# Kernel optimization log

Measured on AMD Instinct MI355X. Metric: run time of the kernel, lower is better.

The kernel has to match this reference:

```python
"""Two layers of a hybrid decoder trunk with parallel gated token mixers.

Input  x: (BATCH, SEQ, D_MODEL) float32.  Output: (BATCH, SEQ, D_MODEL).
N_META learned meta tokens are prepended (positions 0..15), flow through every
layer, and are dropped from the output. Per layer (sandwich RMSNorm):
  h = h + RMSNorm_post(W_out( sum_b sigmoid(gate_b(x)) * W_b(mixer_b(x)) )),  x = RMSNorm_pre(h)
  mixers: A = HGRN2 gated linear recurrence with state expansion (chunked),
          B = GLA linear attention with low-rank forget gate (chunked),
          C = differential softmax attention with ALiBi (128-query blocks).
  h = h + RMSNorm_post(ConvGLU-FFN(RMSNorm_pre(h)))  (causal depthwise conv, width 3).
"""
import math
import jax, jax.numpy as jnp
from jax import lax
import numpy as np

D_MODEL = 1024
BATCH = 2
SEQ = 8192
DEPTH = 2

N_META = 16
CHUNK = 16
Q_BLOCK = 128
BRANCH_WIDTH = D_MODEL // 2
HGRN_HEADS = 4
HGRN_EXPAND = 128
HGRN_FDIM = HGRN_HEADS * HGRN_EXPAND
HGRN_DV = BRANCH_WIDTH // HGRN_HEADS
GLA_HEADS = 4
GLA_DK = 64
GLA_DV = BRANCH_WIDTH // GLA_HEADS
GLA_GATE_RANK = 16
GLA_GATE_NORMALIZER = 16.0
DIFF_HEADS = 4
DIFF_DH = 64
DIFF_DV = BRANCH_WIDTH // DIFF_HEADS
D_FF = 2816
CONV_WIDTH = 3
EPS = 1e-6
MASK_VALUE = -1e30

IN_SPLITS = (HGRN_FDIM, HGRN_FDIM, BRANCH_WIDTH, BRANCH_WIDTH,
             GLA_HEADS * GLA_DK, GLA_HEADS * GLA_DK, BRANCH_WIDTH, BRANCH_WIDTH, GLA_GATE_RANK,
             DIFF_HEADS * 2 * DIFF_DH, DIFF_HEADS * 2 * DIFF_DH, BRANCH_WIDTH,
             D_MODEL, D_MODEL, D_MODEL)
D_IN = sum(IN_SPLITS)


def rms_norm(x, w):
    xf = x.astype(jnp.float32)
    y = xf * lax.rsqrt(jnp.mean(xf * xf, axis=-1, keepdims=True) + EPS)
    return (y * w.astype(jnp.float32)).astype(x.dtype)


def to_heads(t, n_heads):
    b, l, _ = t.shape
    return t.reshape(b, l, n_heads, -1).transpose(0, 2, 1, 3)


def from_heads(t):
    b, h, l, d = t.shape
    return t.transpose(0, 2, 1, 3).reshape(b, l, h * d)


def chunk_gated_linear_recurrence(q, k, v, g):
    """S_t = diag(exp(g_t)) S_{t-1} + k_t v_t^T,  o_t = S_t^T q_t  (chunkwise form).
    q, k, g: (B,H,L,dk); v: (B,H,L,dv); g = log decay <= 0. Returns (B,H,L,dv)."""
    b, h, l, dk = q.shape
    dv = v.shape[-1]
    n = l // CHUNK
    qf = q.astype(jnp.float32).reshape(b, h, n, CHUNK, dk)
    kf = k.astype(jnp.float32).reshape(b, h, n, CHUNK, dk)
    vf = v.astype(jnp.float32).reshape(b, h, n, CHUNK, dv)
    gc = jnp.cumsum(g.astype(jnp.float32).reshape(b, h, n, CHUNK, dk), axis=3)
    ref = gc[:, :, :, CHUNK // 2 - 1:CHUNK // 2]
    a = jnp.einsum('bhnid,bhnjd->bhnij', qf * jnp.exp(gc - ref), kf * jnp.exp(ref - gc))
    causal = jnp.tril(jnp.ones((CHUNK, CHUNK), dtype=bool))
    o_intra = jnp.einsum('bhnij,bhnjv->bhniv', jnp.where(causal, a, 0.0), vf)
    g_last = gc[:, :, :, -1]
    q_s = qf * jnp.exp(gc)
    k_s = kf * jnp.exp(g_last[:, :, :, None] - gc)

    def step(state, inp):
        q_n, k_n, v_n, gl_n = inp
        o_n = jnp.einsum('bhid,bhdv->bhiv', q_n, state)
        state = jnp.exp(gl_n)[..., None] * state + jnp.einsum('bhjd,bhjv->bhdv', k_n, v_n)
        return state, o_n

    s0 = jnp.zeros((b, h, dk, dv), jnp.float32)
    xs = (jnp.moveaxis(q_s, 2, 0), jnp.moveaxis(k_s, 2, 0), jnp.moveaxis(vf, 2, 0), jnp.moveaxis(g_last, 2, 0))
    _, o_inter = lax.scan(step, s0, xs)
    o = o_intra + jnp.moveaxis(o_inter, 0, 2)
    return o.reshape(b, h, l, dv).astype(v.dtype)


def hgrn2_mixer(hq, hf, hi, hg, lower_bound, norm_w):
    b, l, _ = hq.shape
    q = jax.nn.silu(to_heads(hq, HGRN_HEADS))
    f = to_heads(hf, HGRN_HEADS).astype(jnp.float32)
    lb = lower_bound.astype(jnp.float32).reshape(HGRN_HEADS, 1, HGRN_EXPAND)
    forget = lb + (1.0 - lb) * jax.nn.sigmoid(f)
    k = (1.0 - forget).astype(hq.dtype)
    o = chunk_gated_linear_recurrence(q, k, to_heads(hi, HGRN_HEADS), jnp.log(forget))
    o = o.transpose(0, 2, 1, 3)
    gate = hg.reshape(b, l, HGRN_HEADS, HGRN_DV)
    o = rms_norm(o, norm_w) * jax.nn.silu(gate)
    return o.reshape(b, l, BRANCH_WIDTH)


def gla_mixer(gq, gk, gv, gg, g_lowrank, gate_up, gate_bias, norm_w):
    b, l, _ = gq.shape
    q = to_heads(gq, GLA_HEADS) * (GLA_DK ** -0.5)
    k = to_heads(gk, GLA_HEADS)
    v = to_heads(gv, GLA_HEADS)
    logit = (g_lowrank @ gate_up + gate_bias).astype(jnp.float32)
    g = to_heads(jax.nn.log_sigmoid(logit) / GLA_GATE_NORMALIZER, GLA_HEADS)
    o = chunk_gated_linear_recurrence(q, k, v, g).transpose(0, 2, 1, 3)
    gate = gg.reshape(b, l, GLA_HEADS, GLA_DV)
    o = rms_norm(o, norm_w) * jax.nn.silu(gate)
    return o.reshape(b, l, BRANCH_WIDTH)


def diff_attention_mixer(dq, dk, dv, lam, lambda_init, subln_w):
    b, l, _ = dq.shape
    q = dq.reshape(b, l, DIFF_HEADS, 2, DIFF_DH).transpose(0, 2, 3, 1, 4)
    k = dk.reshape(b, l, DIFF_HEADS, 2, DIFF_DH).transpose(0, 2, 3, 1, 4)
    v = to_heads(dv, DIFF_HEADS)
    slopes = 2.0 ** (-8.0 * jnp.arange(1, DIFF_HEADS + 1, dtype=jnp.float32) / DIFF_HEADS)
    k_pos = jnp.arange(l)
    scale = DIFF_DH ** -0.5

    def attend(q_blk, q_pos):
        dist = (q_pos[:, None] - k_pos[None, :]).astype(jnp.float32)
        s = jnp.einsum('bhmqd,bhmkd->bhmqk', q_blk, k, preferred_element_type=jnp.float32) * scale
        s = s - slopes[:, None, None, None] * dist
        s = jnp.where(dist >= 0, s, MASK_VALUE)
        p = jax.nn.softmax(s, axis=-1)
        p = p[:, :, 0] - lam * p[:, :, 1]
        return jnp.einsum('bhqk,bhkv->bhqv', p.astype(v.dtype), v)

    o_meta = attend(q[:, :, :, :N_META], jnp.arange(N_META))
    n_blk = (l - N_META) // Q_BLOCK
    q_real = q[:, :, :, N_META:].reshape(b, DIFF_HEADS, 2, n_blk, Q_BLOCK, DIFF_DH)
    q_real = jnp.moveaxis(q_real, 3, 0)
    pos_real = N_META + jnp.arange(n_blk * Q_BLOCK).reshape(n_blk, Q_BLOCK)
    o_real = lax.map(lambda xs: attend(xs[0], xs[1]), (q_real, pos_real))
    o_real = jnp.moveaxis(o_real, 0, 2).reshape(b, DIFF_HEADS, n_blk * Q_BLOCK, DIFF_DV)
    o = jnp.concatenate([o_meta, o_real], axis=2)
    o = rms_norm(o, subln_w) * (1.0 - lambda_init)
    return from_heads(o)


def conv_ffn(h, w_gate, w_up, conv_w, conv_b, w_down):
    l = h.shape[1]
    u = h @ w_gate
    up = jnp.pad(u, ((0, 0), (CONV_WIDTH - 1, 0), (0, 0)))
    c = conv_b
    for j in range(CONV_WIDTH):
        c = c + conv_w[j] * up[:, j:j + l]
    return (jax.nn.gelu(c) * (h @ w_up)) @ w_down


def setup_inputs(seed: int = 0) -> dict:
    key = jax.random.key(seed)
    ks = iter(jax.random.split(key, 32))

    def nrm(shape, scale):
        return jax.random.normal(next(ks), shape, jnp.float32) * scale

    def gain(shape):
        return 1.0 + nrm(shape, 0.01)

    return {
        "x": nrm((BATCH, SEQ, D_MODEL), 1.0),
        "meta_tokens": nrm((N_META, D_MODEL), 1.0),
        "hgrn_lower_bounds": nrm((DEPTH, HGRN_FDIM), 0.1),
        "norm_mix_pre": gain((DEPTH, D_MODEL)),
        "w_in": nrm((DEPTH, D_MODEL, D_IN), D_MODEL ** -0.5),
        "hgrn_norm_w": gain((DEPTH, HGRN_DV)),
        "gla_gate_up": nrm((DEPTH, GLA_GATE_RANK, GLA_HEADS * GLA_DK), GLA_GATE_RANK ** -0.5),
        "gla_gate_bias": nrm((DEPTH, GLA_HEADS * GLA_DK), 0.01),
        "gla_norm_w": gain((DEPTH, GLA_DV)),
        "diff_lambda_q1": nrm((DEPTH, DIFF_DH), 0.1),
        "diff_lambda_k1": nrm((DEPTH, DIFF_DH), 0.1),
        "diff_lambda_q2": nrm((DEPTH, DIFF_DH), 0.1),
        "diff_lambda_k2": nrm((DEPTH, DIFF_DH), 0.1),
        "diff_subln_w": gain((DEPTH, DIFF_DV)),
        "w_branch_hgrn": nrm((DEPTH, BRANCH_WIDTH, D_MODEL), BRANCH_WIDTH ** -0.5),
        "w_branch_gla": nrm((DEPTH, BRANCH_WIDTH, D_MODEL), BRANCH_WIDTH ** -0.5),
        "w_branch_diff": nrm((DEPTH, BRANCH_WIDTH, D_MODEL), BRANCH_WIDTH ** -0.5),
        "w_out": nrm((DEPTH, D_MODEL, D_MODEL), D_MODEL ** -0.5),
        "norm_mix_post": gain((DEPTH, D_MODEL)),
        "norm_ffn_pre": gain((DEPTH, D_MODEL)),
        "ffn_w_gate": nrm((DEPTH, D_MODEL, D_FF), D_MODEL ** -0.5),
        "ffn_w_up": nrm((DEPTH, D_MODEL, D_FF), D_MODEL ** -0.5),
        "ffn_conv_w": nrm((DEPTH, CONV_WIDTH, D_FF), CONV_WIDTH ** -0.5),
        "ffn_conv_b": nrm((DEPTH, D_FF), 0.01),
        "ffn_w_down": nrm((DEPTH, D_FF, D_MODEL), D_FF ** -0.5),
        "norm_ffn_post": gain((DEPTH, D_MODEL)),
    }


def reference(x, meta_tokens, hgrn_lower_bounds, norm_mix_pre, w_in, hgrn_norm_w, gla_gate_up,
              gla_gate_bias, gla_norm_w, diff_lambda_q1, diff_lambda_k1, diff_lambda_q2,
              diff_lambda_k2, diff_subln_w, w_branch_hgrn, w_branch_gla, w_branch_diff, w_out,
              norm_mix_post, norm_ffn_pre, ffn_w_gate, ffn_w_up, ffn_conv_w, ffn_conv_b,
              ffn_w_down, norm_ffn_post):
    b = x.shape[0]
    meta = jnp.broadcast_to(meta_tokens.astype(x.dtype)[None], (b, N_META, D_MODEL))
    h = jnp.concatenate([meta, x], axis=1)
    lb_step = jax.nn.softmax(hgrn_lower_bounds.astype(jnp.float32), axis=0)
    lower_bounds = jnp.cumsum(lb_step, axis=0) - lb_step[0]
    split_at = np.cumsum(IN_SPLITS)[:-1].tolist()
    for layer in range(DEPTH):
        xn = rms_norm(h, norm_mix_pre[layer])
        (hq, hf, hi, hg, gq, gk, gv, gg, g_lr, dq, dk, dv,
         m_hgrn, m_gla, m_diff) = jnp.split(xn @ w_in[layer], split_at, axis=-1)
        o_hgrn = hgrn2_mixer(hq, hf, hi, hg, lower_bounds[layer], hgrn_norm_w[layer])
        o_gla = gla_mixer(gq, gk, gv, gg, g_lr, gla_gate_up[layer], gla_gate_bias[layer], gla_norm_w[layer])
        lambda_init = 0.8 - 0.6 * math.exp(-0.3 * layer)
        lam = (jnp.exp(jnp.sum(diff_lambda_q1[layer] * diff_lambda_k1[layer]).astype(jnp.float32))
               - jnp.exp(jnp.sum(diff_lambda_q2[layer] * diff_lambda_k2[layer]).astype(jnp.float32))
               + lambda_init)
        o_diff = diff_attention_mixer(dq, dk, dv, lam, lambda_init, diff_subln_w[layer])
        merged = (jax.nn.sigmoid(m_hgrn) * (o_hgrn @ w_branch_hgrn[layer])
                  + jax.nn.sigmoid(m_gla) * (o_gla @ w_branch_gla[layer])
                  + jax.nn.sigmoid(m_diff) * (o_diff @ w_branch_diff[layer]))
        h = h + rms_norm(merged @ w_out[layer], norm_mix_post[layer])
        xn = rms_norm(h, norm_ffn_pre[layer])
        f = conv_ffn(xn, ffn_w_gate[layer], ffn_w_up[layer], ffn_conv_w[layer], ffn_conv_b[layer], ffn_w_down[layer])
        h = h + rms_norm(f, norm_ffn_post[layer])
    return h[:, N_META:]
```

## Files before the change

kernel.hip:

```cpp
#include <hip/hip_runtime.h>
#include <hip/hip_cooperative_groups.h>
#include <cstdio>
#include <cstdint>
namespace cg = cooperative_groups;

#define LAS __attribute__((address_space(3)))
typedef unsigned short u16;
typedef short bf16x8 __attribute__((ext_vector_type(8)));
typedef float f32x4 __attribute__((ext_vector_type(4)));
typedef unsigned u32x2 __attribute__((ext_vector_type(2)));
typedef unsigned u32x4 __attribute__((ext_vector_type(4)));

constexpr int NB = 2, TS = 8192, NMETA = 16, LSEQ = TS + NMETA, DM = 1024, DEPTH = 2;
constexpr int MREAL = NB * TS;
constexpr int MROWS = MREAL + NB * NMETA;
constexpr int DIN = 8208, DFF = 2816;
constexpr int NP = 5376;
constexpr float EPS = 1e-6f;
constexpr float LOG2E = 1.4426950408889634f;
constexpr int C_HQ = 0, C_HF = 512, C_HG = 1024, C_GG = 1536, C_DK = 2048, C_DV = 2560, C_GQ = 3072, C_GK = 3328, C_GL = 3584, C_HI = 3840, C_GV = 4352, C_DQ = 4864;
constexpr int S_HQ = 0, S_HF = 512, S_HI = 1024, S_HG = 1536, S_GQ = 2048, S_GK = 2304, S_GV = 2560, S_GG = 3072, S_GLR = 3584, S_DQ = 3600, S_DK = 4112, S_DV = 4624, S_M = 5136;

constexpr size_t MiB = 1u << 20;
constexpr size_t WS_CTL = 0;
// ... 504 lines not shown
            for (int m = 0; m < 4; ++m) { const int row = row0 + ai * 128 + m * 16;
#pragma unroll
                for (int bj = 0; bj < 2; ++bj) { const int col = col0 + bj * 128;
                    const u32x4 g = *(const u32x4*)(P + (size_t)row * NP + br * 1024 + col);
                    u32x4 old = (u32x4){0u, 0u, 0u, 0u}; if (br > 0) old = *(const u32x4*)(MG + (size_t)row * DM + col);
                    const f32x4 a0 = acc[ai][bj][m][0], a1 = acc[ai][bj][m][1];
                    u32x4 o;
                    o.x = pk2(__uint_as_float(old.x << 16) + __uint_as_float(g.x << 16) * a0.x, __uint_as_float(old.x & 0xffff0000u) + __uint_as_float(g.x & 0xffff0000u) * a0.y);
                    o.y = pk2(__uint_as_float(old.y << 16) + __uint_as_float(g.y << 16) * a0.z, __uint_as_float(old.y & 0xffff0000u) + __uint_as_float(g.y & 0xffff0000u) * a0.w);
                    o.z = pk2(__uint_as_float(old.z << 16) + __uint_as_float(g.z << 16) * a1.x, __uint_as_float(old.z & 0xffff0000u) + __uint_as_float(g.z & 0xffff0000u) * a1.y);
                    o.w = pk2(__uint_as_float(old.w << 16) + __uint_as_float(g.w << 16) * a1.z, __uint_as_float(old.w & 0xffff0000u) + __uint_as_float(g.w & 0xffff0000u) * a1.w);
                    *(u32x4*)(MG + (size_t)row * DM + col) = o; } }
    }
};
struct MergeSched {
    const char* P; const char* Wbr; int G, c;
    __device__ __forceinline__ bool next(int i, pg8::Unit& u) const {
        int pm, pn; if (!pg8::static_tile(i / 3, G, c, 64, 4, pm, pn)) return false; const int br = i % 3;
        const int ocol = br == 0 ? C_HI : (br == 1 ? C_GV : C_DQ);
        u.pm = pm; u.pn = pn; u.z = br; u.A = P + ((size_t)pm * 256 * NP + ocol) * 2; u.B = Wbr + ((size_t)br * 1024 * 512 + (size_t)pn * 256 * 512) * 2; return true;
    }
};
__device__ __forceinline__ void phase_p3b_naive(const Ctx& c, int rg0, int rg1) {
    const u16* P = c.P(); u16* MG = c.XN();
    const int ncg = DM / 64, nu = (rg1 - rg0) * ncg, fr = c.lane & 15, fq = c.lane >> 4;
    for (int u = c.gw; u < nu; u += c.NGW) {
        const int rg = rg0 + u / ncg, cgi = u % ncg, row = rg * 16 + fr;
        f32x4 tot[4];
#pragma unroll
        for (int i = 0; i < 4; ++i) tot[i] = (f32x4){0.f, 0.f, 0.f, 0.f};
#pragma unroll 1
        for (int br = 0; br < 3; ++br) {
            const int ocol = br == 0 ? C_HI : (br == 1 ? C_GV : C_DQ);
            f32x4 acc[4];
#pragma unroll
            for (int i = 0; i < 4; ++i) acc[i] = (f32x4){0.f, 0.f, 0.f, 0.f};
            wgemm16<4>(P + (size_t)row * NP + ocol + 8 * fq, true, (const u16*)(c.ws + W_BR) + (size_t)br * 1024 * 512 + (size_t)(cgi * 64 + fr) * 512 + 8 * fq, (size_t)16 * 512, 512, acc);
#pragma unroll
            for (int nt = 0; nt < 4; ++nt) { const u32x2 g = *(const u32x2*)(P + (size_t)row * NP + br * 1024 + cgi * 64 + nt * 16 + 4 * fq);
                f32x4 gv; gv.x = __uint_as_float(g.x << 16); gv.y = __uint_as_float(g.x & 0xffff0000u); gv.z = __uint_as_float(g.y << 16); gv.w = __uint_as_float(g.y & 0xffff0000u);
                tot[nt] = tot[nt] + gv * acc[nt]; }
        }
#pragma unroll
        for (int nt = 0; nt < 4; ++nt) store4_bf16(MG + (size_t)row * DM + cgi * 64 + nt * 16 + 4 * fq, tot[nt]);
    }
}
template <int MODE> __device__ __forceinline__ void phase_p5_naive(const Ctx& c, int l, int rg0, int rg1, int fb) {
    const u16* XN = c.XN(); u16* ACT = (u16*)(c.ws + WS_ARENA); const u16* Wgu = (const u16*)(c.ws + W_GU);
    const float* cw = c.pp->in[22] + (size_t)l * 3 * DFF; const float* cb = c.pp->in[23] + (size_t)l * DFF;
    const int ncg = DFF / 16, nu = (rg1 - rg0) * ncg, fr = c.lane & 15, fq = c.lane >> 4;
    if ((int)blockIdx.x < fb) return;
    const bf16x8 z = {0, 0, 0, 0, 0, 0, 0, 0};
    for (int u = c.gw - fb * 8; u < nu; u += c.NGW - fb * 8) {
        const int rg = rg0 + u / ncg, cgi = u % ncg, row = MODE == 0 ? rg * 16 + fr : 256 * (8 * rg + (fr >> 1)) + (fr & 1), r1 = prev_row(row), r2 = prev_row(r1);
        const int ch0 = cgi * 16, j = ch0 >> 7, cin = ch0 & 127;
        const u16* a0 = XN + (size_t)row * DM + 8 * fq; const u16* a1 = XN + (size_t)(r1 < 0 ? 0 : r1) * DM + 8 * fq; const u16* a2 = XN + (size_t)(r2 < 0 ? 0 : r2) * DM + 8 * fq;
        const u16* bg = Wgu + (size_t)(256 * j + cin + fr) * DM + 8 * fq; const u16* bu = bg + (size_t)128 * DM;
        f32x4 g0 = {0.f, 0.f, 0.f, 0.f}, g1 = g0, g2 = g0, up = g0;
#pragma unroll 8
        for (int k0 = 0; k0 < DM; k0 += 32) {
            const bf16x8 wg = *(const bf16x8*)(bg + k0), wu = *(const bf16x8*)(bu + k0), x0 = *(const bf16x8*)(a0 + k0);
            bf16x8 x1 = *(const bf16x8*)(a1 + k0), x2 = *(const bf16x8*)(a2 + k0); x1 = r1 >= 0 ? x1 : z; x2 = r2 >= 0 ? x2 : z;
            g0 = __builtin_amdgcn_mfma_f32_16x16x32_bf16(wg, x0, g0, 0, 0, 0); up = __builtin_amdgcn_mfma_f32_16x16x32_bf16(wu, x0, up, 0, 0, 0);
            g1 = __builtin_amdgcn_mfma_f32_16x16x32_bf16(wg, x1, g1, 0, 0, 0); g2 = __builtin_amdgcn_mfma_f32_16x16x32_bf16(wg, x2, g2, 0, 0, 0);
        }
        const int ch = ch0 + 4 * fq;
        const f32x4 w0 = *(const f32x4*)(cw + ch), w1 = *(const f32x4*)(cw + DFF + ch), w2 = *(const f32x4*)(cw + 2 * DFF + ch), bb = *(const f32x4*)(cb + ch);
        const f32x4 cv = bb + w0 * g2 + w1 * g1 + w2 * g0;
        f32x4 o; o.x = gelu_tanh_f(cv.x) * up.x; o.y = gelu_tanh_f(cv.y) * up.y; o.z = gelu_tanh_f(cv.z) * up.z; o.w = gelu_tanh_f(cv.w) * up.w;
        store4_bf16(ACT + (size_t)row * DFF + ch, o);
    }
}

template <int DK, bool HGRN> __device__ __forceinline__ void scan_naive_unit(const Ctx& c, int l, int b, int h) {
    u16* P = c.P();
    LAS float* sq = (LAS float*)c.lds; LAS float* sa = sq + 128; LAS float* sk = sa + 128; LAS float* red = sk + 128;
    const int qc = HGRN ? C_HQ + h * 128 : C_GQ + h * 64, gc = HGRN ? C_HF + h * 128 : C_GL + h * 64, kc = C_GK + h * 64;
    const int vc = (HGRN ? C_HI : C_GV) + h * 128, gatec = (HGRN ? C_HG : C_GG) + h * 128;
    const float* nw = (HGRN ? c.pp->in[5] : c.pp->in[8]) + l * 128;
    constexpr int DH = DK / 2;
    float S[DH];
#pragma unroll
    for (int d = 0; d < DH; ++d) S[d] = 0.f;
    const int t = c.tid, col = (t >> 1) & 127, half = t & 1; const float wn = nw[col];
    for (int p = 0; p < LSEQ; ++p) {
        const int row = row_of(b, p); const u16* pr = P + (size_t)row * NP;
        if (t < DK) { const float a = exp2f(h2f(pr[gc + t])); sq[t] = bf2f(pr[qc + t]); sa[t] = a; sk[t] = HGRN ? 1.f - a : bf2f(pr[kc + t]); }
        __syncthreads();
        float o = 0.f;
        if (t < 256) {
            const float v = bf2f(pr[vc + col]);
#pragma unroll
            for (int d = 0; d < DH; ++d) { const int dd = half * DH + d; S[d] = sa[dd] * S[d] + sk[dd] * v; o += sq[dd] * S[d]; }
        }
        o += __shfl_xor(o, 1);
        const float ss = wave_sum(half == 0 ? o * o : 0.f);
        if (c.lane == 0) red[c.wave] = ss;
        __syncthreads();
        if (t < 256 && half == 0) {
            const float tot = (red[0] + red[1]) + (red[2] + red[3]); const float r = rsqrtf(tot * (1.f / 128.f) + EPS);
            P[(size_t)row * NP + vc + col] = (u16)f2bf(o * r * wn * bf2f(pr[gatec + col]));
        }
        __syncthreads();
    }
}
__device__ __forceinline__ void attn_naive_unit(const Ctx& c, int l, int b, int h, int qb) {
    u16* P = c.P();
    LAS u16* Ks = (LAS u16*)c.lds;
    LAS u16* Vs = Ks + 64 * 128;
    const int i = c.tid >> 3, m = (c.tid >> 2) & 1, part = c.tid & 3, pos = qb * 64 + i; const bool valid = pos < LSEQ;
    const int row = row_of(b, valid ? pos : 0);
    float q[64];
    { const u16* qp = P + (size_t)row * NP + C_DQ + h * 128 + m * 64;
#pragma unroll
      for (int d = 0; d < 64; ++d) q[d] = bf2f(qp[d]); }
    const float slope2 = exp2f(-2.f * (float)(h + 1)) * LOG2E;
    float o[32], mx = -1e30f, ls = 0.f;
#pragma unroll
    for (int e = 0; e < 32; ++e) o[e] = 0.f;
    __syncthreads();
    for (int kt = 0; kt <= qb; ++kt) {
        for (int cc = c.tid; cc < 64 * 32; cc += 512) { const int jj = cc >> 5, ch = cc & 31; const int pj = kt * 64 + jj; const int rj = row_of(b, pj < LSEQ ? pj : 0);
            const u16* src = P + (size_t)rj * NP + (ch < 16 ? C_DK + h * 128 + ch * 8 : C_DV + h * 128 + (ch - 16) * 8);
            const u32x4 v = *(const u32x4*)src; LAS u16* dst = (ch < 16 ? Ks + jj * 128 + ch * 8 : Vs + jj * 128 + (ch - 16) * 8); *(LAS u32x4*)dst = v; }
        __syncthreads();
        for (int jj = 0; jj < 64; ++jj) {
            const int pj = kt * 64 + jj;
            if (valid && pj <= pos) {
                float s = 0.f;
#pragma unroll
                for (int d = 0; d < 64; ++d) s += q[d] * bf2f(Ks[jj * 128 + m * 64 + d]);
                s -= slope2 * (float)(pos - pj);
                const float n1 = fmaxf(mx, s), c1 = exp2f(mx - n1), p1 = exp2f(s - n1); mx = n1; ls = ls * c1 + p1;
#pragma unroll
                for (int e = 0; e < 32; ++e) { const float v = bf2f(Vs[jj * 128 + part * 32 + e]); o[e] = o[e] * c1 + p1 * v; }
            }
        }
        __syncthreads();
    }
    const float lam = ((const float*)(c.ws + WS_LAM))[l]; const float linit = 0.8f - 0.6f * expf(-0.3f * (float)l);
    float ss = 0.f; const float il = valid ? 1.f / ls : 0.f;
#pragma unroll
    for (int e = 0; e < 32; ++e) { const float on = o[e] * il; const float other = __shfl_xor(on, 4); o[e] = on - lam * other; ss += o[e] * o[e]; }
    ss += __shfl_xor(ss, 1); ss += __shfl_xor(ss, 2);
    const float r = rsqrtf(ss * (1.f / 128.f) + EPS) * (1.f - linit);
    if (valid && m == 0) { const float* sw = c.pp->in[13] + l * 128 + part * 32; u16* dst = P + (size_t)row * NP + C_DQ + h * 128 + part * 32;
#pragma unroll
        for (int e = 0; e < 32; ++e) dst[e] = (u16)f2bf(o[e] * r * sw[e]); }
}

namespace fa {
typedef float f32x16 __attribute__((ext_vector_type(16)));
typedef short v4i16_t __attribute__((ext_vector_type(4)));
constexpr int KSTR = 272, VSTR = 320, KBUF = 64 * KSTR, VBUF = 64 * VSTR, STAGE = KBUF + VBUF, XOFF = 2 * STAGE, QSLOT = XOFF + 65536;
static_assert(QSLOT + 64 <= LDS_BYTES, "attention LDS map");
__device__ __forceinline__ constexpr int crowc(int r) { return (r & 3) + 8 * (r >> 2); }
__device__ __forceinline__ unsigned cvtpk(float lo, float hi) { typedef float f2 __attribute__((ext_vector_type(2))); typedef __bf16 b2 __attribute__((ext_vector_type(2))); f2 v = {lo, hi}; b2 b = __builtin_convertvector(v, b2); return __builtin_bit_cast(unsigned, b); }
template <bool DRY> __device__ __forceinline__ void attn_unit(const Ctx& c, int l, int b, int h, int qblk) {
    u16* P = c.P();
    const int tid = c.tid, lane = tid & 63, wave = c.wave, m = wave >> 2, wq = wave & 3, q31 = lane & 31, hi = lane >> 5;
    const bool meta = qblk < 0;
    const int qrow0 = meta ? 0 : 128 * qblk + 32 * wq;
    const bool wave_active = !meta || wq == 0;
    const int qi = qrow0 + q31;
    const bool qvalid = !meta || qi < 16;
    const int qrow = meta ? MREAL + 16 * b + (qvalid ? qi : 0) : b * TS + qi;
    const int posq = meta ? (qvalid ? qi : 0) : 16 + qi;
    const float slope2 = exp2f(-2.f * (float)(h + 1)) * LOG2E;
    bf16x8 qf[4];
    { const u16* qp = P + (size_t)qrow * NP + C_DQ + h * 128 + m * 64 + 8 * hi;
#pragma unroll
      for (int s = 0; s < 4; ++s) qf[s] = *(const bf16x8*)(qp + 16 * s); }
    float cr[16];
#pragma unroll
    for (int r = 0; r < 16; ++r) cr[r] = slope2 * (float)(crowc(r) + 4 * hi);
    f32x16 O[4];
#pragma unroll
    for (int i = 0; i < 4; ++i)
#pragma unroll
        for (int r = 0; r < 16; ++r) O[i][r] = 0.f;
    float mrun = -1e30f, lsum = 0.f;
    const int nreal = meta ? 0 : 2 * qblk + 2, NT = nreal + 1;
    float qb;
    { float s1 = 0.f;
#pragma unroll
      for (int s = 0; s < 4; ++s)
#pragma unroll
          for (int e = 0; e < 8; ++e) s1 += fabsf(__uint_as_float(((unsigned)(unsigned short)qf[s][e]) << 16));
      s1 += __shfl_xor(s1, 32);
      qb = s1 * __uint_as_float(((const unsigned*)(c.ws + WS_KMAX))[4 * l + h]) * 1.01f; }
    u32x4 kreg[2], vreg[2];
    auto load_tile = [&](int it) {
        const bool mt = it >= nreal; const int kt = nreal - 1 - it;
#pragma unroll
        for (int i = 0; i < 2; ++i) { const int cidx = tid + 512 * i, row = cidx >> 4, ch = cidx & 15;
            const bool ok = !mt || row < 16; const int grow = mt ? MREAL + 16 * b + (ok ? row : 0) : b * TS + 64 * kt + row;
            const u16* gp = P + (size_t)grow * NP + h * 128 + ch * 8;
            u32x4 kv = *(const u32x4*)(gp + C_DK), vv = *(const u32x4*)(gp + C_DV);
            if (!ok) { kv = (u32x4){0u, 0u, 0u, 0u}; vv = kv; }
            kreg[i] = kv; vreg[i] = vv; }
    };
    auto store_tile = [&](int buf) {
#pragma unroll
        for (int i = 0; i < 2; ++i) { const int cidx = tid + 512 * i, row = cidx >> 4, ch = cidx & 15;
            *(LAS u32x4*)(c.lds + buf * STAGE + row * KSTR + ch * 16) = kreg[i];
            *(LAS u32x4*)(c.lds + buf * STAGE + KBUF + row * VSTR + ch * 16) = vreg[i]; }
    };
    load_tile(0); store_tile(0);
    __syncthreads();
    const int li = lane & 15, G = lane >> 4;
    int cur = 0;
    for (int it = 0; it < NT; ++it) {
        if (it + 1 < NT) load_tile(it + 1);
        const bool mt = it >= nreal; const int kt = nreal - 1 - it;
        const int tbase = mt ? 0 : 16 + 64 * kt;
        const bool skip = !wave_active || (!mt && 64 * kt > qrow0 + 31);
        if (!skip) {
            const LAS unsigned char* sb = c.lds + cur * STAGE;
            const bool need_mask = mt || (64 * kt + 63 > qrow0);
            f32x16 p0, p1;
#pragma unroll
            for (int r = 0; r < 16; ++r) { p0[r] = 0.f; p1[r] = 0.f; }
            { const LAS unsigned char* kb = sb + q31 * KSTR + (m * 64 + 8 * hi) * 2;
#pragma unroll
              for (int s = 0; s < 4; ++s) { const bf16x8 a0 = *(const LAS bf16x8*)(kb + s * 32); p0 = __builtin_amdgcn_mfma_f32_32x32x16_bf16(a0, qf[s], p0, 0, 0, 0); }
              if (!mt) {
#pragma unroll
                  for (int s = 0; s < 4; ++s) { const bf16x8 a1 = *(const LAS bf16x8*)(kb + 32 * KSTR + s * 32); p1 = __builtin_amdgcn_mfma_f32_32x32x16_bf16(a1, qf[s], p1, 0, 0, 0); } } }
            const float base0 = slope2 * (float)(tbase - posq), base1 = slope2 * (float)(tbase + 32 - posq);
#pragma unroll
            for (int r = 0; r < 16; ++r) { p0[r] += base0 + cr[r]; p1[r] += base1 + cr[r]; }
            if (need_mask) {
                const int lim = min(posq - tbase, (mt ? 16 : 64) - 1) - 4 * hi;
#pragma unroll
                for (int r = 0; r < 16; ++r) { if (crowc(r) > lim) p0[r] = -1e30f; if (crowc(r) + 32 > lim) p1[r] = -1e30f; }
            }
            if (mt) {
#pragma unroll
                for (int r = 0; r < 16; ++r) p1[r] = -1e30f;
            }
            float mx = p0[0];
#pragma unroll
            for (int r = 1; r < 16; ++r) mx = fmaxf(mx, p0[r]);
#pragma unroll
            for (int r = 0; r < 16; ++r) mx = fmaxf(mx, p1[r]);
            mx = fmaxf(mx, __shfl_xor(mx, 32));
            if (__any(mx > mrun)) {
                const float mnew = fmaxf(mrun, mx), alpha = __builtin_amdgcn_exp2f(mrun - mnew); mrun = mnew; lsum *= alpha;
#pragma unroll
                for (int i = 0; i < 4; ++i)
#pragma unroll
                    for (int r = 0; r < 16; ++r) O[i][r] *= alpha;
            }
            float ps = 0.f;
#pragma unroll
            for (int r = 0; r < 16; ++r) { p0[r] = __builtin_amdgcn_exp2f(p0[r] - mrun); p1[r] = __builtin_amdgcn_exp2f(p1[r] - mrun); ps += p0[r] + p1[r]; }
            lsum += ps;
            bf16x8 pf[4];
#pragma unroll
            for (int s = 0; s < 4; ++s) { u32x4 w;
                if (s < 2) { w.x = cvtpk(p0[8 * s + 0], p0[8 * s + 1]); w.y = cvtpk(p0[8 * s + 2], p0[8 * s + 3]); w.z = cvtpk(p0[8 * s + 4], p0[8 * s + 5]); w.w = cvtpk(p0[8 * s + 6], p0[8 * s + 7]); }
                else { const int t = s - 2; w.x = cvtpk(p1[8 * t + 0], p1[8 * t + 1]); w.y = cvtpk(p1[8 * t + 2], p1[8 * t + 3]); w.z = cvtpk(p1[8 * t + 4], p1[8 * t + 5]); w.w = cvtpk(p1[8 * t + 6], p1[8 * t + 7]); }
                pf[s] = __builtin_bit_cast(bf16x8, w); }
            const LAS unsigned char* vb = sb + KBUF + (4 * (G >> 1) + (li >> 2)) * VSTR + (16 * (G & 1) + 4 * (li & 3)) * 2;
            const int nks = mt ? 2 : 4;
#pragma unroll
            for (int s = 0; s < 4; ++s) {
                if (s < nks) {
#pragma unroll
                    for (int blk = 0; blk < 4; ++blk) {
                        const v4i16_t t1 = __builtin_amdgcn_ds_read_tr16_b64_v4i16((LAS v4i16_t*)(vb + (16 * s) * VSTR + blk * 64));
                        const v4i16_t t2 = __builtin_amdgcn_ds_read_tr16_b64_v4i16((LAS v4i16_t*)(vb + (16 * s + 8) * VSTR + blk * 64));
                        const bf16x8 vf = {t1[0], t1[1], t1[2], t1[3], t2[0], t2[1], t2[2], t2[3]};
                        O[blk] = __builtin_amdgcn_mfma_f32_32x32x16_bf16(vf, pf[s], O[blk], 0, 0, 0);
                    }
                }
            }
        }
        bool jump = false;
        if (it + 1 < nreal) {
            const int maxpos = 16 + 64 * (kt - 1) + 63;
            const bool wdone = !wave_active || (qb + slope2 * (float)(maxpos - posq) - mrun < -150.f);
            jump = __syncthreads_and(__all(wdone) ? 1 : 0) != 0;
        }
        if (jump) { load_tile(nreal); store_tile(cur ^ 1); it = nreal - 1; }
        else if (it + 1 < NT) store_tile(cur ^ 1);
        cur ^= 1;
        __syncthreads();
    }
    lsum += __shfl_xor(lsum, 32);
    const float inv = 1.f / lsum;
    LAS float* X = (LAS float*)(c.lds + XOFF);
    if (m == 1) {
#pragma unroll
        for (int i = 0; i < 4; ++i)
#pragma unroll
            for (int r = 0; r < 16; ++r) X[(wq * 64 + i * 16 + r) * 64 + lane] = O[i][r] * inv;
    }
    __syncthreads();
    if (m == 0) {
        const float lam = ((const float*)(c.ws + WS_LAM))[l]; const float linit = 0.8f - 0.6f * expf(-0.3f * (float)l);
        float ss = 0.f;
#pragma unroll
        for (int i = 0; i < 4; ++i)
#pragma unroll
            for (int r = 0; r < 16; ++r) { const float d = O[i][r] * inv - lam * X[(wq * 64 + i * 16 + r) * 64 + lane]; O[i][r] = d; ss += d * d; }
        ss += __shfl_xor(ss, 32);
        const float rn = rsqrtf(ss * (1.f / 128.f) + EPS) * (1.f - linit);
        if (qvalid && wave_active && (!DRY || ss < -1.f)) {
            const float* sw = c.pp->in[13] + l * 128; u16* dst = P + (size_t)qrow * NP + C_DQ + h * 128;
#pragma unroll
            for (int i = 0; i < 4; ++i)
#pragma unroll
                for (int rq = 0; rq < 4; ++rq) { const int dv = 32 * i + 8 * rq + 4 * hi; const f32x4 w = *(const f32x4*)(sw + dv);
                    f32x4 o; o.x = O[i][4 * rq + 0] * rn * w.x; o.y = O[i][4 * rq + 1] * rn * w.y; o.z = O[i][4 * rq + 2] * rn * w.z; o.w = O[i][4 * rq + 3] * rn * w.w;
                    store4_bf16(dst + dv, o); }
        }
    }
    __syncthreads();
}
}

namespace scan {
constexpr int NSS = LSEQ / 16;
constexpr int NSEG = 8;
constexpr int OBOFF = 61440, OBS = 132;
constexpr int KHS = 64;
template <int DK> struct Lay { static constexpr int RS = DK * 2 + 16, QH = 0, QT = QH + 16 * RS, KT = QT + 16 * RS, KHT = KT + 16 * RS, VT = KHT + DK * KHS, DC = VT + 128 * KHS, SIZE = DC + DK * 4; };
static_assert(2 * Lay<128>::SIZE <= OBOFF && OBOFF + 64 * OBS * 4 <= 131072 && (Lay<128>::SIZE % 16) == 0 && (Lay<64>::SIZE % 16) == 0, "scan LDS map");
constexpr size_t SD_SLOT = 65536, SD_OFF = WS_SCAN, DG_OFF = WS_SCAN + 8 * MiB;
struct Raw { u32x2 q, g, k, v; };
__device__ __forceinline__ int rowss(int b, int ss, int tok) { return ss == 0 ? MREAL + 16 * b + tok : b * TS + 16 * (ss - 1) + tok; }
template <int N> __device__ __forceinline__ float dpp_shr(float x) { return __builtin_bit_cast(float, __builtin_amdgcn_update_dpp(0, __builtin_bit_cast(int, x), 0x110 + N, 0xf, 0xf, true)); }
__device__ __forceinline__ float ex2(float x) { return __builtin_amdgcn_exp2f(x); }
__device__ __forceinline__ unsigned cvtpk(float lo, float hi) { typedef float f2 __attribute__((ext_vector_type(2))); typedef __bf16 b2 __attribute__((ext_vector_type(2))); f2 v = {lo, hi}; b2 b = __builtin_convertvector(v, b2); return __builtin_bit_cast(unsigned, b); }
template <int DK, bool HGRN, int MODE, bool DRY> __device__ __forceinline__ void stream(const Ctx& c, int l, int st, int b, int h, int seg) {
    typedef Lay<DK> LY;
    typedef __attribute__((address_space(1))) u16 gu16; typedef __attribute__((address_space(1))) u32x2 gu32x2; typedef __attribute__((address_space(1))) float gf32; typedef __attribute__((address_space(1))) f32x4 gf32x4;
    gu16* P = (gu16*)c.P();
    const int tid = c.tid, lane = tid & 63, wave = c.wave, i16 = lane & 15, g4 = lane >> 4;
    const int qc = HGRN ? C_HQ + h * 128 : C_GQ + h * 64, gc = HGRN ? C_HF + h * 128 : C_GL + h * 64, kc = C_GK + h * 64;
    const int vc = (HGRN ? C_HI : C_GV) + h * 128, gatec = (HGRN ? C_HG : C_GG) + h * 128;
    const float* nw = (HGRN ? c.pp->in[5] : c.pp->in[8]) + l * 128;
    const bool pact = wave < DK / 16;
    const int d0 = pact ? 16 * wave + 4 * g4 : 0;
    const int vtok = tid & 15, vdq = tid >> 4;
    const int ss_b = seg == 0 ? 0 : 64 * seg + 1, ss_e = 64 * seg + 65;
    gf32* SD = (gf32*)(c.ws + SD_OFF); gf32* DG = (gf32*)(c.ws + DG_OFF);
    unsigned* cnt = (unsigned*)(c.ws + WS_CTL) + 2048 + 64 * (l * 16 + st);
    float gsum[4] = {0.f, 0.f, 0.f, 0.f};
    auto load_raw = [&](int ss) -> Raw {
        Raw R; if (ss > NSS - 1) ss = NSS - 1;
        const gu16* pr = P + (size_t)rowss(b, ss, i16) * NP;
        R.q = MODE == 0 ? (u32x2){0u, 0u} : *(const gu32x2*)(pr + qc + d0); R.g = *(const gu32x2*)(pr + gc + d0); R.k = HGRN ? (u32x2){0u, 0u} : *(const gu32x2*)(pr + kc + d0);
        R.v = *(const gu32x2*)(P + (size_t)rowss(b, ss, vtok) * NP + vc + 4 * vdq);
        return R;
    };
    auto prep = [&](const Raw& R, int buf) {
        LAS unsigned char* B = c.lds + buf * LY::SIZE;
        if (pact) {
            float gg[4], q[4], k[4];
            gg[0] = h2f((u16)(R.g.x & 0xffffu)); gg[1] = h2f((u16)(R.g.x >> 16)); gg[2] = h2f((u16)(R.g.y & 0xffffu)); gg[3] = h2f((u16)(R.g.y >> 16));
            q[0] = __uint_as_float(R.q.x << 16); q[1] = __uint_as_float(R.q.x & 0xffff0000u); q[2] = __uint_as_float(R.q.y << 16); q[3] = __uint_as_float(R.q.y & 0xffff0000u);
            if (HGRN) {
#pragma unroll
                for (int e = 0; e < 4; ++e) k[e] = 1.f - ex2(gg[e]);
            } else { k[0] = __uint_as_float(R.k.x << 16); k[1] = __uint_as_float(R.k.x & 0xffff0000u); k[2] = __uint_as_float(R.k.y << 16); k[3] = __uint_as_float(R.k.y & 0xffff0000u); }
            float qh[4], qt[4], kt[4], kh[4], dl[4];
#pragma unroll
            for (int e = 0; e < 4; ++e) {
                float x = gg[e];
                x += dpp_shr<1>(x); x += dpp_shr<2>(x); x += dpp_shr<4>(x); x += dpp_shr<8>(x);
                const float gl = __shfl(x, lane | 15);
                kh[e] = k[e] * ex2(gl - x); dl[e] = ex2(gl); gsum[e] += gl;
                if (MODE == 1) { const float gmid = __shfl(x, (lane & 48) | 7); qh[e] = q[e] * ex2(x); qt[e] = q[e] * ex2(x - gmid); kt[e] = k[e] * ex2(gmid - x); }
            }
            if (MODE == 1) {
                u32x2 w;
                w.x = cvtpk(qh[0], qh[1]); w.y = cvtpk(qh[2], qh[3]); *(LAS u32x2*)(B + LY::QH + i16 * LY::RS + d0 * 2) = w;
                w.x = cvtpk(qt[0], qt[1]); w.y = cvtpk(qt[2], qt[3]); *(LAS u32x2*)(B + LY::QT + i16 * LY::RS + d0 * 2) = w;
                w.x = cvtpk(kt[0], kt[1]); w.y = cvtpk(kt[2], kt[3]); *(LAS u32x2*)(B + LY::KT + i16 * LY::RS + d0 * 2) = w;
            }
            { const unsigned k01 = cvtpk(kh[0], kh[1]), k23 = cvtpk(kh[2], kh[3]); LAS unsigned char* kp = B + LY::KHT + d0 * KHS + (i16 >> 2) * 16 + (i16 & 3) * 2;
              *(LAS u16*)(kp) = (u16)(k01 & 0xffffu); *(LAS u16*)(kp + KHS) = (u16)(k01 >> 16); *(LAS u16*)(kp + 2 * KHS) = (u16)(k23 & 0xffffu); *(LAS u16*)(kp + 3 * KHS) = (u16)(k23 >> 16); }
            if (i16 == 15) *(LAS f32x4*)(B + LY::DC + d0 * 4) = (f32x4){dl[0], dl[1], dl[2], dl[3]};
        }
        { const unsigned v0 = R.v.x, v1 = R.v.y; LAS unsigned char* vt = B + LY::VT + (4 * vdq) * KHS + (vtok >> 2) * 16 + (vtok & 3) * 2;
          *(LAS u16*)(vt) = (u16)(v0 & 0xffffu); *(LAS u16*)(vt + KHS) = (u16)(v0 >> 16); *(LAS u16*)(vt + 2 * KHS) = (u16)(v1 & 0xffffu); *(LAS u16*)(vt + 3 * KHS) = (u16)(v1 >> 16); }
    };
    f32x4 T[DK / 16];
#pragma unroll
    for (int r = 0; r < DK / 16; ++r) T[r] = (f32x4){0.f, 0.f, 0.f, 0.f};
    LAS float* OB = (LAS float*)(c.lds + OBOFF);
#define SC_BAR() do { asm volatile("s_waitcnt lgkmcnt(0)" ::: "memory"); __builtin_amdgcn_s_barrier(); asm volatile("" ::: "memory"); } while (0)
    for (int i = tid; i < 2 * (DK + 128) * 4; i += 512) { const int buf = i / ((DK + 128) * 4), j = i % ((DK + 128) * 4); *(LAS u32x2*)(c.lds + buf * LY::SIZE + LY::KHT + j * 16 + 8) = (u32x2){0u, 0u}; }
    if (MODE == 1 && seg > 0) {
        if (tid == 0) { unsigned sp = 0; while (__hip_atomic_load(cnt, __ATOMIC_RELAXED, __HIP_MEMORY_SCOPE_AGENT) < (unsigned)(NSEG - 1)) { __builtin_amdgcn_s_sleep(8); if (++sp > (1u << 22)) break; }
            __builtin_amdgcn_fence(__ATOMIC_ACQUIRE, "agent"); asm volatile("s_waitcnt vmcnt(0)" ::: "memory"); }
        __syncthreads();
#pragma unroll 1
        for (int s2 = 0; s2 < seg; ++s2) {
            const gf32* sd = SD + (size_t)(st * (NSEG - 1) + s2) * (SD_SLOT / 4); const gf32* dg = DG + (size_t)(st * NSEG + s2) * 128;
#pragma unroll
            for (int r = 0; r < DK / 16; ++r) { const f32x4 dec = *(const gf32x4*)(dg + 16 * r + 4 * g4);
#pragma unroll
                for (int e = 0; e < 4; ++e) T[r][e] = T[r][e] * dec[e] + sd[(size_t)(16 * r + 4 * g4 + e) * 128 + 16 * wave + i16]; }
        }
    }
    auto mfma_stage = [&](int ss) {
        const LAS unsigned char* B = c.lds + (ss & 1) * LY::SIZE;
        const bf16x8 vf = *(const LAS bf16x8*)(B + LY::VT + (16 * wave + i16) * KHS + 16 * g4);
        if (MODE == 1) {
            f32x4 o = (f32x4){0.f, 0.f, 0.f, 0.f};
#pragma unroll
            for (int s = 0; s < DK / 32; ++s) {
                const u32x2 alo = *(const LAS u32x2*)(B + LY::QH + i16 * LY::RS + (32 * s + 4 * g4) * 2), ahi = *(const LAS u32x2*)(B + LY::QH + i16 * LY::RS + (32 * s + 16 + 4 * g4) * 2);
                const u32x4 aw = {alo.x, alo.y, ahi.x, ahi.y};
                u32x4 bw; bw.x = cvtpk(T[2 * s][0], T[2 * s][1]); bw.y = cvtpk(T[2 * s][2], T[2 * s][3]); bw.z = cvtpk(T[2 * s + 1][0], T[2 * s + 1][1]); bw.w = cvtpk(T[2 * s + 1][2], T[2 * s + 1][3]);
                o = __builtin_amdgcn_mfma_f32_16x16x32_bf16(__builtin_bit_cast(bf16x8, aw), __builtin_bit_cast(bf16x8, bw), o, 0, 0, 0);
            }
            f32x4 at = (f32x4){0.f, 0.f, 0.f, 0.f};
#pragma unroll
            for (int s = 0; s < DK / 32; ++s) {
                const bf16x8 ka = *(const LAS bf16x8*)(B + LY::KT + i16 * LY::RS + (32 * s + 8 * g4) * 2), qa = *(const LAS bf16x8*)(B + LY::QT + i16 * LY::RS + (32 * s + 8 * g4) * 2);
                at = __builtin_amdgcn_mfma_f32_16x16x32_bf16(ka, qa, at, 0, 0, 0);
            }
#pragma unroll
            for (int r = 0; r < 4; ++r) if (4 * g4 + r > i16) at[r] = 0.f;
            const bf16x8 a16 = __builtin_bit_cast(bf16x8, (u32x4){cvtpk(at[0], at[1]), cvtpk(at[2], at[3]), 0u, 0u});
            o = __builtin_amdgcn_mfma_f32_16x16x32_bf16(a16, vf, o, 0, 0, 0);
            const int slot = ss == 0 ? 0 : ((ss - 1) & 3);
#pragma unroll
            for (int r = 0; r < 4; ++r) OB[(slot * 16 + 4 * g4 + r) * OBS + 16 * wave + i16] = o[r];
        }
#pragma unroll
        for (int r = 0; r < DK / 16; ++r) {
            const f32x4 dec = *(const LAS f32x4*)(B + LY::DC + (16 * r + 4 * g4) * 4);
            const bf16x8 kh = *(const LAS bf16x8*)(B + LY::KHT + (16 * r + i16) * KHS + 16 * g4);
            T[r] = __builtin_amdgcn_mfma_f32_16x16x32_bf16(kh, vf, T[r] * dec, 0, 0, 0);
        }
    };
    Raw RA, RB;
    const int ntok_part = tid >> 3, part = tid & 7;
    LAS float* NWL = (LAS float*)(c.lds + OBOFF + 64 * OBS * 4);
    if (MODE == 1 && tid < 128) NWL[tid] = nw[tid];
    auto step = [&](int ss, Raw& RX, const bool gend) {
        u32x2 gw[4]; const int ntok = ss == 0 ? 16 : 64; const int nrow = ss == 0 ? MREAL + 16 * b + (ntok_part & 15) : b * TS + 16 * (ss - 4) + ntok_part;
        if (MODE == 1 && gend) { const gu16* gp = P + (size_t)nrow * NP + gatec + 16 * part;
#pragma unroll
            for (int j = 0; j < 4; ++j) gw[j] = *(const gu32x2*)(gp + 4 * j); }
        if (wave < 4) { if (ss + 1 < ss_e) prep(RX, (ss + 1) & 1); RX = load_raw(ss + 3); mfma_stage(ss); }
        else          { mfma_stage(ss); if (ss + 1 < ss_e) prep(RX, (ss + 1) & 1); RX = load_raw(ss + 3); }
        SC_BAR();
        if (MODE == 1 && gend) {
            if (ntok_part < ntok && (!DRY || T[0][0] == 12345.678f)) {
                f32x4 ov[4]; float sq = 0.f;
#pragma unroll
                for (int j = 0; j < 4; ++j) { ov[j] = *(const LAS f32x4*)(OB + ntok_part * OBS + 16 * part + 4 * j); sq += (ov[j].x * ov[j].x + ov[j].y * ov[j].y) + (ov[j].z * ov[j].z + ov[j].w * ov[j].w); }
                sq += __shfl_xor(sq, 1); sq += __shfl_xor(sq, 2); sq += __shfl_xor(sq, 4);
                const float rn = rsqrtf(sq * (1.f / 128.f) + EPS);
                gu16* op = P + (size_t)nrow * NP + vc + 16 * part;
#pragma unroll
                for (int j = 0; j < 4; ++j) { const f32x4 w = *(const LAS f32x4*)(NWL + 16 * part + 4 * j);
                    u32x2 ow; ow.x = cvtpk(ov[j].x * rn * w.x * __uint_as_float(gw[j].x << 16), ov[j].y * rn * w.y * __uint_as_float(gw[j].x & 0xffff0000u));
                    ow.y = cvtpk(ov[j].z * rn * w.z * __uint_as_float(gw[j].y << 16), ov[j].w * rn * w.w * __uint_as_float(gw[j].y & 0xffff0000u));
                    *(gu32x2*)(op + 4 * j) = ow; }
            }
            SC_BAR();
        }
// ... 175 lines not shown
```

Measured before the change: 3.384 ms.

## Triple-buffer attention K/V tiles with prefetch distance two and single barrier

Restructures the differential-attention inner loop into a three-stage LDS ring with two register tile sets, so global loads are issued two iterations ahead. The early-exit vote now goes through LDS flags under one lightweight barrier (lgkmcnt wait plus s_barrier) instead of __syncthreads_and followed by a second __syncthreads. Pointers are cast to the global address space so the compiler emits global rather than flat loads and stores, and the per-row ALiBi offsets are recomputed instead of held in registers. The aim is to hide load latency and cut barrier count, at the cost of more registers and LDS, with the X scratch buffer now overlapping the stage buffers.

```diff
diff --git a/kernel.hip b/kernel.hip
--- a/kernel.hip
+++ b/kernel.hip
@@ -680,12 +680,13 @@
 namespace fa {
 typedef float f32x16 __attribute__((ext_vector_type(16)));
 typedef short v4i16_t __attribute__((ext_vector_type(4)));
-constexpr int KSTR = 272, VSTR = 320, KBUF = 64 * KSTR, VBUF = 64 * VSTR, STAGE = KBUF + VBUF, XOFF = 2 * STAGE, QSLOT = XOFF + 65536;
-static_assert(QSLOT + 64 <= LDS_BYTES, "attention LDS map");
+constexpr int KSTR = 272, VSTR = 320, KBUF = 64 * KSTR, VBUF = 64 * VSTR, STAGE = KBUF + VBUF, XOFF = 0  , QSLOT = 141312, FLAGS = QSLOT + 64;
+static_assert(3 * STAGE <= QSLOT && 65536 <= QSLOT && FLAGS + 64 <= LDS_BYTES - 256, "attention LDS map");
 __device__ __forceinline__ constexpr int crowc(int r) { return (r & 3) + 8 * (r >> 2); }
 __device__ __forceinline__ unsigned cvtpk(float lo, float hi) { typedef float f2 __attribute__((ext_vector_type(2))); typedef __bf16 b2 __attribute__((ext_vector_type(2))); f2 v = {lo, hi}; b2 b = __builtin_convertvector(v, b2); return __builtin_bit_cast(unsigned, b); }
 template <bool DRY> __device__ __forceinline__ void attn_unit(const Ctx& c, int l, int b, int h, int qblk) {
-    u16* P = c.P();
+    typedef __attribute__((address_space(1))) u16 gu16; typedef __attribute__((address_space(1))) u32x4 gu32x4; typedef __attribute__((address_space(1))) u32x2 gu32x2; typedef __attribute__((address_space(1))) bf16x8 gbf16x8;
+    gu16* P = (gu16*)c.P();
     const int tid = c.tid, lane = tid & 63, wave = c.wave, m = wave >> 2, wq = wave & 3, q31 = lane & 31, hi = lane >> 5;
     const bool meta = qblk < 0;
     const int qrow0 = meta ? 0 : 128 * qblk + 32 * wq;
@@ -696,12 +697,9 @@
     const int posq = meta ? (qvalid ? qi : 0) : 16 + qi;
     const float slope2 = exp2f(-2.f * (float)(h + 1)) * LOG2E;
     bf16x8 qf[4];
-    { const u16* qp = P + (size_t)qrow * NP + C_DQ + h * 128 + m * 64 + 8 * hi;
-#pragma unroll
-      for (int s = 0; s < 4; ++s) qf[s] = *(const bf16x8*)(qp + 16 * s); }
-    float cr[16];
-#pragma unroll
-    for (int r = 0; r < 16; ++r) cr[r] = slope2 * (float)(crowc(r) + 4 * hi);
+    { const gu16* qp = P + (size_t)qrow * NP + C_DQ + h * 128 + m * 64 + 8 * hi;
+#pragma unroll
+      for (int s = 0; s < 4; ++s) qf[s] = *(const gbf16x8*)(qp + 16 * s); }
     f32x16 O[4];
 #pragma unroll
     for (int i = 0; i < 4; ++i)
@@ -717,29 +715,28 @@
           for (int e = 0; e < 8; ++e) s1 += fabsf(__uint_as_float(((unsigned)(unsigned short)qf[s][e]) << 16));
       s1 += __shfl_xor(s1, 32);
       qb = s1 * __uint_as_float(((const unsigned*)(c.ws + WS_KMAX))[4 * l + h]) * 1.01f; }
-    u32x4 kreg[2], vreg[2];
-    auto load_tile = [&](int it) {
+    struct TReg { u32x4 k[2], v[2]; };
+    auto load_tile = [&](int it, TReg& R) {
+        if (it > NT - 1) it = NT - 1;
         const bool mt = it >= nreal; const int kt = nreal - 1 - it;
 #pragma unroll
         for (int i = 0; i < 2; ++i) { const int cidx = tid + 512 * i, row = cidx >> 4, ch = cidx & 15;
             const bool ok = !mt || row < 16; const int grow = mt ? MREAL + 16 * b + (ok ? row : 0) : b * TS + 64 * kt + row;
-            const u16* gp = P + (size_t)grow * NP + h * 128 + ch * 8;
-            u32x4 kv = *(const u32x4*)(gp + C_DK), vv = *(const u32x4*)(gp + C_DV);
+            const gu16* gp = P + (size_t)grow * NP + h * 128 + ch * 8;
+            u32x4 kv = *(const gu32x4*)(gp + C_DK), vv = *(const gu32x4*)(gp + C_DV);
             if (!ok) { kv = (u32x4){0u, 0u, 0u, 0u}; vv = kv; }
-            kreg[i] = kv; vreg[i] = vv; }
+            R.k[i] = kv; R.v[i] = vv; }
     };
-    auto store_tile = [&](int buf) {
+    auto store_tile = [&](int buf, const TReg& R) {
 #pragma unroll
         for (int i = 0; i < 2; ++i) { const int cidx = tid + 512 * i, row = cidx >> 4, ch = cidx & 15;
-            *(LAS u32x4*)(c.lds + buf * STAGE + row * KSTR + ch * 16) = kreg[i];
-            *(LAS u32x4*)(c.lds + buf * STAGE + KBUF + row * VSTR + ch * 16) = vreg[i]; }
+            *(LAS u32x4*)(c.lds + buf * STAGE + row * KSTR + ch * 16) = R.k[i];
+            *(LAS u32x4*)(c.lds + buf * STAGE + KBUF + row * VSTR + ch * 16) = R.v[i]; }
     };
-    load_tile(0); store_tile(0);
-    __syncthreads();
+#define FA_BAR() do { asm volatile("s_waitcnt lgkmcnt(0)" ::: "memory"); __builtin_amdgcn_s_barrier(); asm volatile("" ::: "memory"); } while (0)
+    volatile LAS int* flags = (volatile LAS int*)(c.lds + FLAGS);
     const int li = lane & 15, G = lane >> 4;
-    int cur = 0;
-    for (int it = 0; it < NT; ++it) {
-        if (it + 1 < NT) load_tile(it + 1);
+    auto compute = [&](int it, int cur) {
         const bool mt = it >= nreal; const int kt = nreal - 1 - it;
         const int tbase = mt ? 0 : 16 + 64 * kt;
         const bool skip = !wave_active || (!mt && 64 * kt > qrow0 + 31);
@@ -755,9 +752,9 @@
               if (!mt) {
 #pragma unroll
                   for (int s = 0; s < 4; ++s) { const bf16x8 a1 = *(const LAS bf16x8*)(kb + 32 * KSTR + s * 32); p1 = __builtin_amdgcn_mfma_f32_32x32x16_bf16(a1, qf[s], p1, 0, 0, 0); } } }
-            const float base0 = slope2 * (float)(tbase - posq), base1 = slope2 * (float)(tbase + 32 - posq);
-#pragma unroll
-            for (int r = 0; r < 16; ++r) { p0[r] += base0 + cr[r]; p1[r] += base1 + cr[r]; }
+            const float base0 = slope2 * (float)(tbase - posq + 4 * hi), base1 = base0 + slope2 * 32.f;
+#pragma unroll
+            for (int r = 0; r < 16; ++r) { const float t = slope2 * (float)crowc(r); p0[r] += base0 + t; p1[r] += base1 + t; }
             if (need_mask) {
                 const int lim = min(posq - tbase, (mt ? 16 : 64) - 1) - 4 * hi;
 #pragma unroll
@@ -805,17 +802,42 @@
                 }
             }
         }
+    };
+    int it = 0, cur = 0;
+    auto iter = [&](TReg& R1, TReg& R2) -> bool {
+        if (it + 2 < NT) load_tile(it + 2, R2);
+        compute(it, cur);
+        const int nxt = cur == 2 ? 0 : cur + 1;
+        if (it + 1 < NT) store_tile(nxt, R1);
+        const int kt = nreal - 1 - it;
+        bool wdone = false;
+        if (it + 1 < nreal) { const int maxpos = 16 + 64 * (kt - 1) + 63; wdone = __all(!wave_active || (qb + slope2 * (float)(maxpos - posq) - mrun < -150.f)); }
+        if (lane == 0) flags[(it & 1) * 8 + wave] = wdone ? 1 : 0;
+        FA_BAR();
         bool jump = false;
-        if (it + 1 < nreal) {
-            const int maxpos = 16 + 64 * (kt - 1) + 63;
-            const bool wdone = !wave_active || (qb + slope2 * (float)(maxpos - posq) - mrun < -150.f);
-            jump = __syncthreads_and(__all(wdone) ? 1 : 0) != 0;
-        }
-        if (jump) { load_tile(nreal); store_tile(cur ^ 1); it = nreal - 1; }
-        else if (it + 1 < NT) store_tile(cur ^ 1);
-        cur ^= 1;
-        __syncthreads();
-    }
+        if (it + 1 < nreal) { int a = 1;
+#pragma unroll
+            for (int w = 0; w < 8; ++w) a &= flags[(it & 1) * 8 + w];
+            jump = a != 0; }
+        cur = nxt;
+        if (jump) {
+            load_tile(nreal, R2); const int st2 = cur == 2 ? 0 : cur + 1; store_tile(st2, R2); cur = st2; it = nreal;
+            FA_BAR();
+            compute(it, cur);
+            FA_BAR();
+            return false;
+        }
+        ++it;
+        return it < NT;
+    };
+    TReg RA, RB;
+    load_tile(0, RA); store_tile(0, RA);
+    if (NT > 1) load_tile(1, RA);
+    FA_BAR();
+    for (;;) { if (!iter(RA, RB)) break; if (!iter(RB, RA)) break; }
+    asm volatile("s_waitcnt vmcnt(0)" ::: "memory");
+    FA_BAR();
+#undef FA_BAR
     lsum += __shfl_xor(lsum, 32);
     const float inv = 1.f / lsum;
     LAS float* X = (LAS float*)(c.lds + XOFF);
@@ -836,13 +858,13 @@
         ss += __shfl_xor(ss, 32);
         const float rn = rsqrtf(ss * (1.f / 128.f) + EPS) * (1.f - linit);
         if (qvalid && wave_active && (!DRY || ss < -1.f)) {
-            const float* sw = c.pp->in[13] + l * 128; u16* dst = P + (size_t)qrow * NP + C_DQ + h * 128;
+            const float* sw = c.pp->in[13] + l * 128; gu16* dst = P + (size_t)qrow * NP + C_DQ + h * 128;
 #pragma unroll
             for (int i = 0; i < 4; ++i)
 #pragma unroll
                 for (int rq = 0; rq < 4; ++rq) { const int dv = 32 * i + 8 * rq + 4 * hi; const f32x4 w = *(const f32x4*)(sw + dv);
                     f32x4 o; o.x = O[i][4 * rq + 0] * rn * w.x; o.y = O[i][4 * rq + 1] * rn * w.y; o.z = O[i][4 * rq + 2] * rn * w.z; o.w = O[i][4 * rq + 3] * rn * w.w;
-                    store4_bf16(dst + dv, o); }
+                    { u32x2 ow; ow.x = pk2(o.x, o.y); ow.y = pk2(o.z, o.w); *(gu32x2*)(dst + dv) = ow; } }
         }
     }
     __syncthreads();
```

Measured after the change: 3.324 ms. No clear change (-1.8%).
